# Kernel optimization log

Measured on AMD Instinct MI355X. Metric: run time of the kernel, lower is better.

## Reference

```python
import jax, jax.numpy as jnp
from jax import lax

D_MODEL = 2048
BATCH = 4
SEQ = 8192
DEPTH = 1

GRID_W = 64
CTX_LEN = 256
NH_A = 8
DK_A = 128
DV_A = 256
QK_A = NH_A * DK_A
V_A = NH_A * DV_A
CONV_W = 3
CHUNK = 64
M_INIT = -1e30
NH_B = 16
NKV_B = 4
HD_B = 128
Q_B = NH_B * HD_B
KV_B = NKV_B * HD_B
ROT_HALF = HD_B // 2
ROPE_THETA = 10000.0
Q_BLOCK = 128
EPS = 1e-6
ALPHA = (2 * DEPTH) ** 0.25
BETA = (8 * DEPTH) ** -0.25
KV_WIDTHS = (2 * QK_A, V_A, 4 * NH_A, KV_B, KV_B)
N_KV = 2 * QK_A + V_A + 4 * NH_A + 2 * KV_B
OUT_WIDTHS = (V_A, V_A, Q_B, Q_B, 2 * D_MODEL)
N_IN = N_KV + 2 * V_A + 2 * Q_B + 2 * D_MODEL


def _split(p, widths, start=0):
    outs = []
    off = start
    for w in widths:
        outs.append(p[..., off:off + w])
        off += w
    return outs


def layer_norm(x, w=None, b=None):
    xf = x.astype(jnp.float32)
    mu = xf.mean(-1, keepdims=True)
    var = jnp.mean(jnp.square(xf - mu), -1, keepdims=True)
    y = (xf - mu) * lax.rsqrt(var + EPS)
    if w is not None:
        y = y * w.astype(jnp.float32) + b.astype(jnp.float32)
    return y.astype(x.dtype)


def rms_norm(x, w):
    xf = x.astype(jnp.float32)
    y = xf * lax.rsqrt(jnp.mean(jnp.square(xf), -1, keepdims=True) + EPS)
    return (y * w.astype(jnp.float32)).astype(x.dtype)


def dwconv_centred(x, w, b):
    T = x.shape[1]
    pad = CONV_W // 2
    xp = jnp.pad(x, ((0, 0), (pad, CONV_W - 1 - pad), (0, 0)))
    y = b
    for j in range(CONV_W):
        y = y + xp[:, j:j + T] * w[j]
    return y


def rope_tables(n):
    rows_n = n // GRID_W
    row = jnp.repeat(jnp.arange(rows_n), GRID_W).astype(jnp.float32)
    col = jnp.tile(jnp.arange(GRID_W), rows_n).astype(jnp.float32)
    inv = ROPE_THETA ** (-jnp.arange(0, ROT_HALF, 2, dtype=jnp.float32) / ROT_HALF)
    ang_r = row[:, None] * inv[None]
    ang_c = col[:, None] * inv[None]
    return (jnp.cos(ang_r), jnp.sin(ang_r), jnp.cos(ang_c), jnp.sin(ang_c))


def _rot(xh, cos, sin):
    h = xh.shape[-1] // 2
    x1, x2 = xh[..., :h], xh[..., h:]
    cos = cos[None, :, None, :]
    sin = sin[None, :, None, :]
    return jnp.concatenate([x1 * cos - x2 * sin, x1 * sin + x2 * cos], axis=-1)


def apply_rope_2d(x, rope):
    cr, sr, cc, sc = rope
    xf = x.astype(jnp.float32)
    y = jnp.concatenate([_rot(xf[..., :ROT_HALF], cr, sr),
                         _rot(xf[..., ROT_HALF:], cc, sc)], axis=-1)
    return y.astype(x.dtype)


def zero_state(b):
    return (jnp.zeros((b, NH_A, DV_A, DK_A), jnp.float32),
            jnp.zeros((b, NH_A, DK_A), jnp.float32),
            jnp.full((b, NH_A), M_INIT, jnp.float32))


def mlstm_chunked(q, k, v, log_i, log_f, state):
    B, T, H, _ = q.shape
    nc = T // CHUNK

    def to_chunks(a):
        a = a.reshape((B, nc, CHUNK, H) + a.shape[3:])
        return jnp.moveaxis(a, (1, 3), (0, 2))

    tril = jnp.tril(jnp.ones((CHUNK, CHUNK), bool))

    def step(carry, xs):
        C0, n0, m0 = carry
        qc, kc, vc, ic, fc = xs
        b = jnp.cumsum(fc, axis=-1)
        d = jnp.where(tril, b[..., :, None] - b[..., None, :] + ic[..., None, :], -jnp.inf)
        m_inter = b + m0[..., None]
        m = jnp.maximum(m_inter, d.max(-1))
        w = jnp.exp(d - m[..., None])
        a = jnp.exp(m_inter - m)
        s = jnp.einsum('bhjd,bhsd->bhjs', qc, kc) * w
        num = (a[..., None] * jnp.einsum('bhvd,bhjd->bhjv', C0, qc)
               + jnp.einsum('bhjs,bhsv->bhjv', s, vc))
        den = a * jnp.einsum('bhd,bhjd->bhj', n0, qc) + s.sum(-1)
        h = num / jnp.maximum(jnp.abs(den), jnp.exp(-m))[..., None]
        m_end = m[..., -1]
        w_end = jnp.exp(b[..., -1:] - b + ic - m_end[..., None])
        a_end = a[..., -1]
        C = a_end[..., None, None] * C0 + jnp.einsum('bhs,bhsv,bhsd->bhvd', w_end, vc, kc)
        n = a_end[..., None] * n0 + jnp.einsum('bhs,bhsd->bhd', w_end, kc)
        return (C, n, m_end), h

    xs = tuple(to_chunks(a) for a in (q, k, v, log_i, log_f))
    state, h = lax.scan(step, state, xs)
    h = jnp.moveaxis(h, (0, 2), (1, 3)).reshape(B, T, H, v.shape[-1])
    return h, state


def mlstm_final_state(k, v, log_i, log_f):
    b = jnp.cumsum(log_f, axis=1)
    g = b[:, -1:] - b + log_i
    m = g.max(axis=1)
    w = jnp.exp(g - m[:, None])
    C = jnp.einsum('bth,bthv,bthd->bhvd', w, v, k)
    n = jnp.einsum('bth,bthd->bhd', w, k)
    return (C, n, m)


def _flip(*arrs):
    return [jnp.flip(a, axis=1) for a in arrs]


def mlstm_inputs(qk_pre, v_a, if_a, conv_w, conv_b, b_if):
    B, T = v_a.shape[:2]
    qk = jax.nn.silu(dwconv_centred(qk_pre, conv_w, conv_b)).astype(jnp.float32)
    q = qk[..., :QK_A].reshape(B, T, NH_A, DK_A)
    k = qk[..., QK_A:].reshape(B, T, NH_A, DK_A) * (DK_A ** -0.5)
    v = v_a.astype(jnp.float32).reshape(B, T, NH_A, DV_A)
    gt = (if_a + b_if).astype(jnp.float32).reshape(B, T, 4, NH_A)
    fwd = (gt[:, :, 0], jax.nn.log_sigmoid(gt[:, :, 1]))
    bwd = (gt[:, :, 2], jax.nn.log_sigmoid(gt[:, :, 3]))
    return q, k, v, fwd, bwd


def attn_kv(k_b, v_b, k_norm_w, rope):
    B, T = k_b.shape[:2]
    k = rms_norm(k_b.reshape(B, T, NKV_B, HD_B), k_norm_w)
    if rope is not None:
        k = apply_rope_2d(k, rope)
    return k, v_b.reshape(B, T, NKV_B, HD_B)


def attend_blocks(q, k_all, v_all):
    B, S = q.shape[:2]
    G = NH_B // NKV_B
    nb = S // Q_BLOCK
    qb = q.reshape(B, nb, Q_BLOCK, NKV_B, G, HD_B).transpose(1, 0, 2, 3, 4, 5)
    scale = HD_B ** -0.5

    def one(qblk):
        s = jnp.einsum('bqkgd,btkd->bkgqt', qblk, k_all).astype(jnp.float32) * scale
        p = jax.nn.softmax(s, axis=-1).astype(v_all.dtype)
        return jnp.einsum('bkgqt,btkd->bqkgd', p, v_all)

    o = lax.map(one, qb)
    return o.transpose(1, 0, 2, 3, 4, 5).reshape(B, S, Q_B)


def branch_merge(h_a, o_attn, o_a, z_a, z_b, g_logits, mh_norm_w, w_ba, w_bb, w_out):
    B, T = h_a.shape[:2]
    h = rms_norm(h_a, mh_norm_w.reshape(NH_A, DV_A)).reshape(B, T, V_A)
    y_a = (jax.nn.sigmoid(o_a) * h * jax.nn.silu(z_a)) @ w_ba
    y_b = (o_attn * jax.nn.silu(z_b)) @ w_bb
    g_a, g_b = jnp.split(g_logits, 2, axis=-1)
    return (jax.nn.sigmoid(g_a) * y_a + jax.nn.sigmoid(g_b) * y_b) @ w_out


def trunk_layer(x, ctx, c, c_ctx, rope, w_mod, b_mod, w_in, b_if, conv_w, conv_b,
                mh_norm_w, q_norm_w, k_norm_w, w_ba, w_bb, w_out, ln_w, ln_b, update_ctx):
    B, S = x.shape[:2]
    T_c = ctx.shape[1]
    shift, scale, gate = [m[:, None, :] for m in jnp.split(jax.nn.silu(c) @ w_mod + b_mod, 3, axis=-1)]
    shift_c, scale_c, gate_c = jnp.split(jax.nn.silu(c_ctx) @ w_mod + b_mod, 3, axis=-1)
    u = layer_norm(x) * (1 + scale) + shift
    u_c = layer_norm(ctx) * (1 + scale_c) + shift_c
    p = u @ w_in
    p_c = u_c @ (w_in if update_ctx else w_in[:, :N_KV])

    qk_c, va_c, if_c, kb_c, vb_c = _split(p_c, KV_WIDTHS)
    qc, kc, vc, gf_c, gb_c = mlstm_inputs(qk_c, va_c, if_c, conv_w, conv_b, b_if)
    k_bc, v_bc = attn_kv(kb_c, vb_c, k_norm_w, None)
    if update_ctx:
        h_cf, st_f = mlstm_chunked(qc, kc, vc, *gf_c, zero_state(B))
        h_cb, st_b = mlstm_chunked(*_flip(qc, kc, vc, *gb_c), zero_state(B))
        h_c = (h_cf + jnp.flip(h_cb, axis=1)).astype(ctx.dtype)
        o_ac, z_ac, q_bc, z_bc, g_c = _split(p_c, OUT_WIDTHS, N_KV)
        q_bc = rms_norm(q_bc.reshape(B, T_c, NH_B, HD_B), q_norm_w)
        o_attn_c = attend_blocks(q_bc, k_bc, v_bc)
        out_c = branch_merge(h_c, o_attn_c, o_ac, z_ac, z_bc, g_c, mh_norm_w, w_ba, w_bb, w_out)
        ctx_new = layer_norm(ALPHA * ctx + gate_c * out_c, ln_w, ln_b)
    else:
        st_f = mlstm_final_state(kc, vc, *gf_c)
        st_b = mlstm_final_state(*_flip(kc, vc, *gb_c))
        ctx_new = ctx

    qk_l, va_l, if_l, kb_l, vb_l = _split(p, KV_WIDTHS)
    o_a, z_a, q_b, z_b, g_l = _split(p, OUT_WIDTHS, N_KV)
    ql, kl, vl, gf_l, gb_l = mlstm_inputs(qk_l, va_l, if_l, conv_w, conv_b, b_if)
    h_f, _ = mlstm_chunked(ql, kl, vl, *gf_l, st_f)
    h_b, _ = mlstm_chunked(*_flip(ql, kl, vl, *gb_l), st_b)
    h_l = (h_f + jnp.flip(h_b, axis=1)).astype(x.dtype)

    q_l = apply_rope_2d(rms_norm(q_b.reshape(B, S, NH_B, HD_B), q_norm_w), rope)
    k_bl, v_bl = attn_kv(kb_l, vb_l, k_norm_w, rope)
    k_all = jnp.concatenate([k_bc, k_bl], axis=1)
    v_all = jnp.concatenate([v_bc, v_bl], axis=1)
    o_attn = attend_blocks(q_l, k_all, v_all)

    out = branch_merge(h_l, o_attn, o_a, z_a, z_b, g_l, mh_norm_w, w_ba, w_bb, w_out)
    x_new = layer_norm(ALPHA * x + gate * out, ln_w, ln_b)
    return x_new, ctx_new


def setup_inputs(seed: int = 0) -> dict:
    key = jax.random.key(seed)
    ks = jax.random.split(key, 20)
    D = D_MODEL
    nrm = jax.random.normal
    b_if_i = 0.1 * nrm(ks[8], (DEPTH, 2, 1, NH_A))
    b_if_f = 3.0 + 0.5 * nrm(ks[9], (DEPTH, 2, 1, NH_A))
    b_if = jnp.concatenate([b_if_i, b_if_f], axis=2).reshape(DEPTH, 4 * NH_A)
    return {
# ... rest of the reference not shown
```

## Files before the change

### kernel.hip

```cpp
#include <hip/hip_runtime.h>
#include <hip/hip_cooperative_groups.h>
#include <cstdio>
#include <cstdint>
namespace cg = cooperative_groups;

constexpr int DM = 2048, NB = 4, SEQ = 8192, CTXL = 256;
constexpr int M_TOK = NB * SEQ, M_CTX = NB * CTXL, M_ALL = M_TOK + M_CTX;
constexpr int SKV = CTXL + SEQ;
constexpr int N_IN = 17440, N1P = 17664;
constexpr float LN_EPS = 1e-6f;
constexpr float ALPHA_DN = 1.189207115002721f;
constexpr int LDS_BYTES = 132 * 1024;

constexpr size_t SZ_W2 = (size_t)2048 * 2048 * 2;
constexpr size_t SZ_ALL = (size_t)M_ALL * 2048 * 2;
constexpr size_t SZ_TOK = (size_t)M_TOK * 2048 * 2;
constexpr size_t SZ_KV = (size_t)NB * SKV * 512 * 2;
constexpr size_t OFF_WT_BA = 0, OFF_WT_BB = SZ_W2, OFF_WT_OUT = 2 * SZ_W2;
constexpr size_t OFF_MOD = 3 * SZ_W2;
constexpr size_t OFF_ROPE = OFF_MOD + 131072;
constexpr size_t OFF_U = OFF_ROPE + 32768;
constexpr size_t OFF_QAKA = OFF_U;
constexpr size_t OFF_QKPRE = OFF_U + SZ_ALL;
constexpr size_t OFF_HF = OFF_QKPRE, OFF_MERGED = OFF_QKPRE;
// ... 463 lines not shown
  }
}

namespace att {
constexpr int D = 128, NW = 8, QBLK = 32, KVBLK = 64;
constexpr float SCALE = 0.088388347648318440f;
constexpr float THR = 8.f;
constexpr int LDQ = 2048, LDK = 512;
constexpr size_t SHM_V = KVBLK * D * 2, SHM_K = KVBLK * D * 2, SHM_ATTN = 2 * SHM_V + 2 * SHM_K + NW * 64 * 4;
#define KSWZ(row, colB) ((row) * 256 + ((colB) ^ (((row) & 7) << 4)))
#define SBAR() __builtin_amdgcn_sched_barrier(0)
__device__ __forceinline__ int crow(int r, int hi) { return (r & 3) + 8 * (r >> 2) + 4 * hi; }
__device__ __forceinline__ unsigned cvtpk(float lo, float hi) { unsigned r; asm volatile("v_cvt_pk_bf16_f32 %0, %1, %2" : "=v"(r) : "v"(lo), "v"(hi)); return r; }
__device__ __forceinline__ void partialSM(f32x16& p0, f32x16& p1, float& m_reg, float& mn, float& alpha) {
  constexpr float C = SCALE * 1.4426950408889634f;
  float pmax = p0[0]; for (int r = 1; r < 16; ++r) pmax = fmaxf(pmax, p0[r]); for (int r = 0; r < 16; ++r) pmax = fmaxf(pmax, p1[r]);
  { auto rr = __builtin_amdgcn_permlane32_swap(__float_as_uint(pmax), __float_as_uint(pmax), false, false);
    pmax = fmaxf(__uint_as_float(rr[0]), __uint_as_float(rr[1])); }
  if (__builtin_expect(__all(pmax - m_reg <= THR / SCALE), 1)) { mn = m_reg; alpha = 1.f; }
  else { mn = fmaxf(m_reg, pmax); alpha = __builtin_amdgcn_exp2f((m_reg - mn) * C); m_reg = mn; }
  float mnC = -mn * C;
  for (int r = 0; r < 16; ++r) p0[r] = fmaf(p0[r], C, mnC); for (int r = 0; r < 16; ++r) p1[r] = fmaf(p1[r], C, mnC);
  for (int r = 0; r < 16; ++r) p0[r] = __builtin_amdgcn_exp2f(p0[r]);
}
__device__ __forceinline__ void finishSM(f32x16& p0, f32x16& p1, float alpha, float& l_reg, bf16x8& pa0, bf16x8& pa1, bf16x8& pa2, bf16x8& pa3) {
  for (int r = 0; r < 16; ++r) p1[r] = __builtin_amdgcn_exp2f(p1[r]);
  float ps = 0; for (int r = 0; r < 16; ++r) ps += p0[r]; for (int r = 0; r < 16; ++r) ps += p1[r];
  { auto rr = __builtin_amdgcn_permlane32_swap(__float_as_uint(ps), __float_as_uint(ps), false, false);
    ps = __uint_as_float(rr[0]) + __uint_as_float(rr[1]); }
  l_reg = l_reg * alpha + ps;
#define PK4(P, BASE, OUT) do { unsigned a0 = cvtpk(P[BASE + 0], P[BASE + 1]), a1 = cvtpk(P[BASE + 2], P[BASE + 3]);   \
    unsigned b0 = cvtpk(P[BASE + 4], P[BASE + 5]), b1 = cvtpk(P[BASE + 6], P[BASE + 7]);                              \
    auto r0 = __builtin_amdgcn_permlane32_swap(a0, b0, false, false); auto r1 = __builtin_amdgcn_permlane32_swap(a1, b1, false, false); \
    u32x4 w = {r0[0], r1[0], r0[1], r1[1]}; OUT = *reinterpret_cast<bf16x8*>(&w); } while (0)
  PK4(p0, 0, pa0); PK4(p0, 8, pa1); PK4(p1, 0, pa2); PK4(p1, 8, pa3);
#undef PK4
}
__device__ __forceinline__ void qkt(f32x16& p0, f32x16& p1, const char* Ks, const bf16x8* qr, int r32, int hi) {
  p0 = f32x16{}; p1 = f32x16{};
  for (int d0 = 0; d0 < 8; ++d0) { int cb = (d0 * 16 + hi * 8) * 2;
    bf16x8 b0 = *reinterpret_cast<const bf16x8*>(Ks + KSWZ(r32, cb));
    bf16x8 b1 = *reinterpret_cast<const bf16x8*>(Ks + KSWZ(32 + r32, cb));
    p0 = __builtin_amdgcn_mfma_f32_32x32x16_bf16(b0, qr[d0], p0, 0, 0, 0);
    p1 = __builtin_amdgcn_mfma_f32_32x32x16_bf16(b1, qr[d0], p1, 0, 0, 0); }
}
__device__ __forceinline__ int v_st(int k, int c) { const int kk = (k & ~0xC) | ((k & 4) << 1) | ((k & 8) >> 1); return ((kk >> 3) * 4 + (c >> 5)) * 512 + ((kk & 7) * 32 + (c & 31)) * 2; }
__device__ __forceinline__ int v_rd_base(int lane) { return ((lane & 3) << 3) | (((lane >> 2) & 3) << 6) | (((lane >> 4) & 1) << 5) | (((lane >> 5) & 1) << 8); }
constexpr int v_rd_off(int d0, int ks, int half) { return d0 * 512 + ks * 4096 + half * 2048; }
template <int OFF> __device__ __forceinline__ s16x4 tr_read(int vb) {
  s16x4 r; asm volatile("ds_read_b64_tr_b16 %0, %1 offset:%2" : "=&v"(r) : "v"(vb), "i"(OFF) : "memory"); return r;
}
#define PKLH(L, H) (bf16x8){L[0], L[1], L[2], L[3], H[0], H[1], H[2], H[3]}
template <int D0> __device__ __forceinline__ void pv_one(f32x16& od, int vb, bf16x8 pa0, bf16x8 pa1, bf16x8 pa2, bf16x8 pa3) {
  const s16x4 l0 = tr_read<v_rd_off(D0, 0, 0)>(vb), h0 = tr_read<v_rd_off(D0, 0, 1)>(vb), l1 = tr_read<v_rd_off(D0, 1, 0)>(vb), h1 = tr_read<v_rd_off(D0, 1, 1)>(vb);
  const s16x4 l2 = tr_read<v_rd_off(D0, 2, 0)>(vb), h2 = tr_read<v_rd_off(D0, 2, 1)>(vb), l3 = tr_read<v_rd_off(D0, 3, 0)>(vb), h3 = tr_read<v_rd_off(D0, 3, 1)>(vb);
  asm volatile("s_waitcnt lgkmcnt(0)" ::: "memory"); SBAR();
  od = __builtin_amdgcn_mfma_f32_32x32x16_bf16(pa0, PKLH(l0, h0), od, 0, 0, 0);
  od = __builtin_amdgcn_mfma_f32_32x32x16_bf16(pa1, PKLH(l1, h1), od, 0, 0, 0);
  od = __builtin_amdgcn_mfma_f32_32x32x16_bf16(pa2, PKLH(l2, h2), od, 0, 0, 0);
  od = __builtin_amdgcn_mfma_f32_32x32x16_bf16(pa3, PKLH(l3, h3), od, 0, 0, 0);
}
__device__ __forceinline__ void pv_d0(f32x16* o, int vb, bf16x8 pa0, bf16x8 pa1, bf16x8 pa2, bf16x8 pa3) {
  pv_one<0>(o[0], vb, pa0, pa1, pa2, pa3); pv_one<1>(o[1], vb, pa0, pa1, pa2, pa3); pv_one<2>(o[2], vb, pa0, pa1, pa2, pa3); pv_one<3>(o[3], vb, pa0, pa1, pa2, pa3);
}
__device__ __forceinline__ void attn_dense_body(bf16_t* __restrict__ Qb, const bf16_t* __restrict__ Kh, const bf16_t* __restrict__ Vh, int seq, char* lds) {
  int tid_l = threadIdx.x; asm volatile("" : "+v"(tid_l)); const int tid = tid_l, wid = tid >> 6, lane = tid & 63, r32 = lane & 31, hi = lane >> 5;
  char* V_lds = lds; char* K_lds = lds + 2 * SHM_V;
  float* wsf = (float*)(lds + 2 * SHM_V + 2 * SHM_K) + wid * 64; float* li_l = wsf; float* al_l = wsf + 32;
  float m_reg = -1e30f, l_reg = 0; f32x16 o[4] = {}; bf16x8 qr[8];
  const bf16_t* Qw = Qb + (long)(wid * QBLK + r32) * LDQ + hi * 8;
#pragma unroll
  for (int d0 = 0; d0 < 8; ++d0) qr[d0] = *reinterpret_cast<const bf16x8*>(Qw + d0 * 16);
  const int sr = tid >> 4, sc = (tid & 15) * 8, vst0 = v_st(sr, sc), vst1 = v_st(32 + sr, sc);
  const int vb0 = (int)(uintptr_t)V_lds + v_rd_base(lane);
  struct { bf16x8 vs0, vs1, ks0, ks1; } sr_[1];
#define SLOAD(i, k0) do { sr_[i].vs0 = *reinterpret_cast<const bf16x8*>(&Vh[(long)((k0) + sr) * LDK + sc]); sr_[i].vs1 = *reinterpret_cast<const bf16x8*>(&Vh[(long)((k0) + 32 + sr) * LDK + sc]); \
    sr_[i].ks0 = *reinterpret_cast<const bf16x8*>(&Kh[(long)((k0) + sr) * LDK + sc]); sr_[i].ks1 = *reinterpret_cast<const bf16x8*>(&Kh[(long)((k0) + 32 + sr) * LDK + sc]); } while (0)
#define SWRITE(b, i) do { *(bf16x8*)(V_lds + (b) * SHM_V + vst0) = sr_[i].vs0;          \
    *(bf16x8*)(V_lds + (b) * SHM_V + vst1) = sr_[i].vs1; int kc = sc * 2;               \
    *(bf16x8*)(K_lds + (b) * SHM_K + KSWZ(sr, kc)) = sr_[i].ks0;                       \
    *(bf16x8*)(K_lds + (b) * SHM_K + KSWZ(32 + sr, kc)) = sr_[i].ks1; } while (0)
#define SWAIT() asm volatile("s_waitcnt vmcnt(0)" ::: "memory")
#define RESC(a) do { if (__any((a) < 1.f)) { if (hi == 0) al_l[r32] = (a); asm volatile("s_waitcnt lgkmcnt(0)" ::: "memory"); \
    for (int d = 0; d < 4; ++d) for (int r = 0; r < 16; ++r) o[d][r] *= al_l[crow(r, hi)]; } } while (0)
  f32x16 pA0, pA1, pB0, pB1; float mnA, mnB, alA, alB; bf16x8 pa0, pa1, pa2, pa3; const int NT = seq / KVBLK;
  constexpr int SE = 0, SO = 0;
  SLOAD(SE, 0); asm volatile("s_waitcnt vmcnt(0)" ::: "memory"); SWRITE(0, SE); __syncthreads();
  qkt(pA0, pA1, K_lds, qr, r32, hi); partialSM(pA0, pA1, m_reg, mnA, alA);
  SLOAD(SO, KVBLK);
  SWAIT(); SWRITE(1, SO); __syncthreads();
  for (int j = 1; j + 1 < NT; j += 2) {
    SBAR(); qkt(pB0, pB1, K_lds + SHM_K, qr, r32, hi);
    finishSM(pA0, pA1, alA, l_reg, pa0, pa1, pa2, pa3); SBAR();
    SLOAD(SO, (j + 1) * KVBLK); SBAR();
    pv_d0(o, vb0, pa0, pa1, pa2, pa3); partialSM(pB0, pB1, m_reg, mnB, alB);
    __syncthreads(); SWAIT(); SWRITE(0, SE);
    RESC(alB); __syncthreads();
    SBAR(); qkt(pA0, pA1, K_lds, qr, r32, hi);
    finishSM(pB0, pB1, alB, l_reg, pa0, pa1, pa2, pa3); SBAR();
    SLOAD(SE, (j + 2) * KVBLK); SBAR();
    pv_d0(o, vb0 + (int)SHM_V, pa0, pa1, pa2, pa3); partialSM(pA0, pA1, m_reg, mnA, alA);
    __syncthreads(); SWAIT(); SWRITE(1, SO);
    RESC(alA); __syncthreads();
  }
  SBAR(); qkt(pB0, pB1, K_lds + SHM_K, qr, r32, hi);
  finishSM(pA0, pA1, alA, l_reg, pa0, pa1, pa2, pa3); SBAR();
  pv_d0(o, vb0, pa0, pa1, pa2, pa3); partialSM(pB0, pB1, m_reg, mnB, alB);
  __syncthreads(); RESC(alB);
  finishSM(pB0, pB1, alB, l_reg, pa0, pa1, pa2, pa3); SBAR();
  pv_d0(o, vb0 + (int)SHM_V, pa0, pa1, pa2, pa3);
  if (hi == 0) li_l[r32] = l_reg; asm volatile("s_waitcnt lgkmcnt(0)" ::: "memory");
  float rli[16];
#pragma unroll
  for (int r = 0; r < 16; ++r) rli[r] = __builtin_amdgcn_rcpf(li_l[crow(r, hi)]);
  bf16_t* qo = Qb + (long)(wid * QBLK + 4 * hi) * LDQ + r32; const bf16_t* zo = qo + (long)((OFF_ZB - OFF_QB) / 2);
  unsigned short zz[64];
#pragma unroll
  for (int r = 0; r < 16; ++r) { const int ro = ((r & 3) + 8 * (r >> 2)) * LDQ;
    zz[4 * r] = zo[ro]; zz[4 * r + 1] = zo[ro + 32]; zz[4 * r + 2] = zo[ro + 64]; zz[4 * r + 3] = zo[ro + 96]; }
  asm volatile("" ::: "memory");
#pragma unroll
  for (int r = 0; r < 16; ++r) { const int ro = ((r & 3) + 8 * (r >> 2)) * LDQ;
    const float v0 = o[0][r] * rli[r] * bf2f(zz[4 * r]), v1 = o[1][r] * rli[r] * bf2f(zz[4 * r + 1]), v2 = o[2][r] * rli[r] * bf2f(zz[4 * r + 2]), v3 = o[3][r] * rli[r] * bf2f(zz[4 * r + 3]);
    qo[ro] = (bf16_t)(cvtpk(v0, v0) & 0xffffu); qo[ro + 32] = (bf16_t)(cvtpk(v1, v1) & 0xffffu); qo[ro + 64] = (bf16_t)(cvtpk(v2, v2) & 0xffffu); qo[ro + 96] = (bf16_t)(cvtpk(v3, v3) & 0xffffu); }
#undef SLOAD
#undef SWRITE
#undef SWAIT
#undef RESC
}
}

namespace ml {
using att::crow; using att::cvtpk; using att::v_st; using att::v_rd_base; using att::v_rd_off; using att::tr_read;
constexpr int O_QS = 0, O_KS = 17408, O_C0 = 34816, O_KTR = 69632, O_VTR = 86016, O_VW = 102400, O_SP = 118784, O_F = 128000;
constexpr int NCH = 132;
template <int KS> __device__ __forceinline__ bf16x8 trfrag(int vb) {
  const s16x4 l = tr_read<v_rd_off(0, KS, 0)>(vb), h = tr_read<v_rd_off(0, KS, 1)>(vb);
  asm volatile("s_waitcnt lgkmcnt(0)" ::: "memory"); SBAR();
  return PKLH(l, h);
}
__device__ __forceinline__ bf16x8 scale_frag(bf16x8 v, const float* we) {
  const u32x4 w = *reinterpret_cast<const u32x4*>(&v); float f[8]; unpack8(w, f);
  const float4 s0 = *(const float4*)we, s1 = *(const float4*)(we + 4);
  f[0] *= s0.x; f[1] *= s0.y; f[2] *= s0.z; f[3] *= s0.w; f[4] *= s1.x; f[5] *= s1.y; f[6] *= s1.z; f[7] *= s1.w;
  const u32x4 o = pack8(f); return *reinterpret_cast<const bf16x8*>(&o);
}
__device__ __forceinline__ int chunk_row0(int c, int b, bool rev) {
  if (!rev) return c < 4 ? M_TOK + b * CTXL + 64 * c : b * SEQ + 64 * (c - 4);
  return c < 4 ? M_TOK + b * CTXL + 64 * (3 - c) : b * SEQ + 64 * (131 - c);
}
__device__ __forceinline__ void gate_scan(float gi, float gf, float bi, float bfb, float& m0, float* S, int lane, int jn) {
  const float li = gi + bi, xf = gf + bfb; const float lf = fminf(xf, 0.f) - __logf(1.0f + __expf(-fabsf(xf)));
  float bb = lf;
#pragma unroll
  for (int o = 1; o < 64; o <<= 1) { const float t = __shfl_up(bb, o); if (lane >= o) bb += t; }
  const float g = li - bb; float cm = g;
#pragma unroll
  for (int o = 1; o < 64; o <<= 1) { const float t = __shfl_up(cm, o); if (lane >= o) cm = fmaxf(cm, t); }
  const float Mx = fmaxf(m0, cm), m = bb + Mx, a = __expf(m0 - Mx), em = __expf(-m);
  const float bL = __shfl(bb, 63), ML = __shfl(Mx, 63), aend = __shfl(a, 63);
  S[jn] = g; S[64 + jn] = Mx; S[128 + jn] = a; S[192 + jn] = em; S[256 + jn] = __expf(g - ML); if (lane == 0) S[320] = aend;
  m0 = bL + ML;
}
__device__ void mlstm_scan(const Params& p, char* lds, int item) {
  int tid_l = threadIdx.x; asm volatile("" : "+v"(tid_l)); const int tid = tid_l, wid = __builtin_amdgcn_readfirstlane(tid >> 6), lane = tid & 63, r32 = lane & 31, hi = lane >> 5;
  const int dir = item & 1, vs = (item >> 1) & 1, bh = item >> 2, b = bh >> 3, h = bh & 7;
  const bool rev = dir != 0, flip = !rev;
  const bf16_t* QK = (const bf16_t*)(p.ws + OFF_QAKA); const bf16_t* VA = (const bf16_t*)(p.ws + OFF_VA); const float* GT = (const float*)(p.ws + OFF_GATES);
  bf16_t* H = (bf16_t*)(p.ws + (rev ? OFF_HB : OFF_HF));
  float* F = (float*)(lds + O_F); float *NQ = F + 768, *RS = F + 832, *N0 = F + 960;
  for (int i = tid; i < 128 * 272 / 4; i += 512) ((unsigned*)(lds + O_C0))[i] = 0u;
  if (tid < 128) N0[tid] = 0.f;
  f32x16 cacc0 = {}, cacc1 = {}; f32x16 acc1 = {}; float nreg = 0.f, m0 = -1e30f;
  const float bi = p.in[7][dir * 16 + h], bfb = p.in[7][dir * 16 + 8 + h];
  const int qrow0 = tid >> 4, qc = (tid & 15) * 8;
  const int jnat = 63 - lane, jg = flip ? lane : jnat;
  bf16x8 q0, q1, k0, k1, v0, v1; float gi1 = 0.f, gf1 = 0.f;
  u32x2 hw0 = {0u, 0u}, hw1 = {0u, 0u}, hw2 = {0u, 0u}, hw3 = {0u, 0u}; bf16_t* hpend = nullptr;
  { const int R0 = chunk_row0(0, b, rev); const bf16_t* qp = QK + (size_t)(R0 + qrow0) * 2048 + h * 128 + qc; const bf16_t* vp = VA + (size_t)(R0 + qrow0) * 2048 + h * 256 + vs * 128 + qc;
    q0 = *(const bf16x8*)qp; q1 = *(const bf16x8*)(qp + 32 * 2048); k0 = *(const bf16x8*)(qp + 1024); k1 = *(const bf16x8*)(qp + 1024 + 32 * 2048);
    v0 = *(const bf16x8*)vp; v1 = *(const bf16x8*)(vp + 32 * 2048);
    if (wid == 0) { const float g0i = GT[(size_t)(R0 + jg) * 32 + dir * 16 + h], g0f = GT[(size_t)(R0 + jg) * 32 + dir * 16 + 8 + h];
      const int R1 = chunk_row0(1, b, rev); gi1 = GT[(size_t)(R1 + jg) * 32 + dir * 16 + h]; gf1 = GT[(size_t)(R1 + jg) * 32 + dir * 16 + 8 + h];
      gate_scan(g0i, g0f, bi, bfb, m0, F, lane, jnat); } }
  const int w4 = wid & 3, t_hi = w4 >> 1, t_lo = w4 & 1;
  const int vt = wid >> 1, jt = wid & 1;
  for (int c = 0; c < NCH; ++c) {
    const int R0 = chunk_row0(c, b, rev); const bool isctx = c < 4;
    float* S = F + (c & 1) * 384; float *G = S, *MX = S + 64, *A = S + 128, *EM = S + 192, *WE = S + 256;
    __syncthreads();
    { const int ra = flip ? 63 - qrow0 : qrow0, rb = flip ? 31 - qrow0 : qrow0 + 32;
    *(bf16x8*)(lds + O_QS + ra * 272 + qc * 2) = q0; *(bf16x8*)(lds + O_QS + rb * 272 + qc * 2) = q1;
    *(bf16x8*)(lds + O_KS + ra * 272 + qc * 2) = k0; *(bf16x8*)(lds + O_KS + rb * 272 + qc * 2) = k1;
    *(bf16x8*)(lds + O_KTR + v_st(ra, qc)) = k0; *(bf16x8*)(lds + O_KTR + v_st(rb, qc)) = k1;
    *(bf16x8*)(lds + O_VTR + v_st(ra, qc)) = v0; *(bf16x8*)(lds + O_VTR + v_st(rb, qc)) = v1;
    { const float wa = WE[ra], wb = WE[rb]; float f[8];
      unpack8(*reinterpret_cast<const u32x4*>(&v0), f);
#pragma unroll
      for (int e = 0; e < 8; ++e) f[e] *= wa;
      *(u32x4*)(lds + O_VW + v_st(ra, qc)) = pack8(f);
      unpack8(*reinterpret_cast<const u32x4*>(&v1), f);
#pragma unroll
      for (int e = 0; e < 8; ++e) f[e] *= wb;
      *(u32x4*)(lds + O_VW + v_st(rb, qc)) = pack8(f); } }
    if (hpend) { *(u32x2*)(hpend) = hw0; *(u32x2*)(hpend + 8) = hw1; *(u32x2*)(hpend + 16) = hw2; *(u32x2*)(hpend + 24) = hw3; hpend = nullptr; }
    if (c + 1 < NCH) { const int R1 = chunk_row0(c + 1, b, rev); const bf16_t* qp = QK + (size_t)(R1 + qrow0) * 2048 + h * 128 + qc; const bf16_t* vp = VA + (size_t)(R1 + qrow0) * 2048 + h * 256 + vs * 128 + qc;
      q0 = *(const bf16x8*)qp; q1 = *(const bf16x8*)(qp + 32 * 2048); k0 = *(const bf16x8*)(qp + 1024); k1 = *(const bf16x8*)(qp + 1024 + 32 * 2048);
      v0 = *(const bf16x8*)vp; v1 = *(const bf16x8*)(vp + 32 * 2048); }
    __syncthreads();
    if (wid < 4) {
      f32x16 pS = {};
      const char* ka = lds + O_KS + (32 * t_hi + r32) * 272 + hi * 16; const char* qb = lds + O_QS + (32 * t_lo + r32) * 272 + hi * 16;
#pragma unroll
      for (int d0 = 0; d0 < 8; ++d0) pS = __builtin_amdgcn_mfma_f32_32x32x16_bf16(*(const bf16x8*)(ka + d0 * 32), *(const bf16x8*)(qb + d0 * 32), pS, 0, 0, 0);
      const int j = 32 * t_lo + r32; const float mxj = MX[j]; float ps = 0.f;
#pragma unroll
      for (int r = 0; r < 16; ++r) { const int s = 32 * t_hi + crow(r, hi); const bool ok = (s >= j);
        const float arg = ok ? (G[s] - mxj) : -1e30f; const float wv = __builtin_amdgcn_exp2f(arg * 1.4426950408889634f); pS[r] *= wv; ps += pS[r]; }
      ps += __shfl_xor(ps, 32); if (hi == 0) RS[t_hi * 64 + j] = ps;
#pragma unroll
      for (int g4 = 0; g4 < 4; ++g4) { u32x2 w; w.x = cvtpk(pS[4 * g4], pS[4 * g4 + 1]); w.y = cvtpk(pS[4 * g4 + 2], pS[4 * g4 + 3]);
        *(u32x2*)(lds + O_SP + j * 144 + (32 * t_hi + 8 * g4 + 4 * hi) * 2) = w; }
    } else {
      const int t4 = tid - 256, jq = t4 >> 2, part = t4 & 3; float sum = 0.f;
      const char* qrow = lds + O_QS + jq * 272 + part * 64;
#pragma unroll
      for (int i = 0; i < 4; ++i) { float f[8]; unpack8(*(const u32x4*)(qrow + 16 * i), f);
#pragma unroll
        for (int e = 0; e < 8; ++e) sum += f[e] * N0[part * 32 + 8 * i + e]; }
      sum += __shfl_xor(sum, 1); sum += __shfl_xor(sum, 2); if (part == 0) NQ[jq] = sum;
    }
    { acc1 = f32x16{};
      const char* ca = lds + O_C0 + (32 * vt + r32) * 272 + hi * 16; const char* qb = lds + O_QS + (32 * jt + r32) * 272 + hi * 16;
#pragma unroll
      for (int d0 = 0; d0 < 8; ++d0) acc1 = __builtin_amdgcn_mfma_f32_32x32x16_bf16(*(const bf16x8*)(ca + d0 * 32), *(const bf16x8*)(qb + d0 * 32), acc1, 0, 0, 0); }
    __syncthreads();
    const float aend = S[320];
    if (wid == 0 && c + 1 < NCH) { gate_scan(gi1, gf1, bi, bfb, m0, F + ((c + 1) & 1) * 384, lane, jnat);
      if (c + 2 < NCH) { const int R2 = chunk_row0(c + 2, b, rev); gi1 = GT[(size_t)(R2 + jg) * 32 + dir * 16 + h]; gf1 = GT[(size_t)(R2 + jg) * 32 + dir * 16 + 8 + h]; } }
    {
      f32x16 acc2 = {};
      const int vbv = (int)(uintptr_t)(lds + O_VTR) + v_rd_base(lane) + vt * 512;
      const char* sb = lds + O_SP + (32 * jt + r32) * 144 + hi * 16;
      const s16x4 l0 = tr_read<v_rd_off(0, 0, 0)>(vbv), h0 = tr_read<v_rd_off(0, 0, 1)>(vbv), l1 = tr_read<v_rd_off(0, 1, 0)>(vbv), h1 = tr_read<v_rd_off(0, 1, 1)>(vbv);
      const s16x4 l2 = tr_read<v_rd_off(0, 2, 0)>(vbv), h2 = tr_read<v_rd_off(0, 2, 1)>(vbv), l3 = tr_read<v_rd_off(0, 3, 0)>(vbv), h3 = tr_read<v_rd_off(0, 3, 1)>(vbv);
      const bf16x8 s0 = *(const bf16x8*)(sb), s1 = *(const bf16x8*)(sb + 32), s2 = *(const bf16x8*)(sb + 64), s3 = *(const bf16x8*)(sb + 96);
      asm volatile("s_waitcnt lgkmcnt(0)" ::: "memory"); SBAR();
      acc2 = __builtin_amdgcn_mfma_f32_32x32x16_bf16(PKLH(l0, h0), s0, acc2, 0, 0, 0);
      acc2 = __builtin_amdgcn_mfma_f32_32x32x16_bf16(PKLH(l1, h1), s1, acc2, 0, 0, 0);
      acc2 = __builtin_amdgcn_mfma_f32_32x32x16_bf16(PKLH(l2, h2), s2, acc2, 0, 0, 0);
      acc2 = __builtin_amdgcn_mfma_f32_32x32x16_bf16(PKLH(l3, h3), s3, acc2, 0, 0, 0);
      const int j = 32 * jt + r32; const float aj = A[j]; const float den = aj * NQ[j] + RS[j] + RS[64 + j];
      const float inv = 1.0f / fmaxf(fabsf(den), EM[j]);
      if (!isctx) { hpend = H + (size_t)(R0 + (flip ? 63 - j : j)) * 2048 + h * 256 + vs * 128 + 32 * vt + 4 * hi;
#define HPK(g4) (u32x2){cvtpk((aj * acc1[4 * g4] + acc2[4 * g4]) * inv, (aj * acc1[4 * g4 + 1] + acc2[4 * g4 + 1]) * inv), cvtpk((aj * acc1[4 * g4 + 2] + acc2[4 * g4 + 2]) * inv, (aj * acc1[4 * g4 + 3] + acc2[4 * g4 + 3]) * inv)}
        hw0 = HPK(0); hw1 = HPK(1); hw2 = HPK(2); hw3 = HPK(3);
#undef HPK
      }
    }
    if (wid == 2 || wid == 3) { const int d = tid - 128; float s = 0.f;
#pragma unroll 8
      for (int si = 0; si < 64; ++si) s += WE[si] * bf2f(*(const bf16_t*)(lds + O_KS + si * 272 + d * 2));
      nreg = aend * nreg + s; N0[d] = nreg; }
    { const int dt = wid & 3, vp2 = (wid >> 2) * 2;
      const int kb = (int)(uintptr_t)(lds + O_KTR) + v_rd_base(lane) + dt * 512;
      const int vb2 = (int)(uintptr_t)(lds + O_VW) + v_rd_base(lane) + vp2 * 512;
      const s16x4 kl0 = tr_read<v_rd_off(0, 0, 0)>(kb), kh0 = tr_read<v_rd_off(0, 0, 1)>(kb), kl1 = tr_read<v_rd_off(0, 1, 0)>(kb), kh1 = tr_read<v_rd_off(0, 1, 1)>(kb);
      const s16x4 kl2 = tr_read<v_rd_off(0, 2, 0)>(kb), kh2 = tr_read<v_rd_off(0, 2, 1)>(kb), kl3 = tr_read<v_rd_off(0, 3, 0)>(kb), kh3 = tr_read<v_rd_off(0, 3, 1)>(kb);
      const s16x4 vl0 = tr_read<v_rd_off(0, 0, 0)>(vb2), vh0 = tr_read<v_rd_off(0, 0, 1)>(vb2), vl1 = tr_read<v_rd_off(0, 1, 0)>(vb2), vh1 = tr_read<v_rd_off(0, 1, 1)>(vb2);
      const s16x4 vl2 = tr_read<v_rd_off(0, 2, 0)>(vb2), vh2 = tr_read<v_rd_off(0, 2, 1)>(vb2), vl3 = tr_read<v_rd_off(0, 3, 0)>(vb2), vh3 = tr_read<v_rd_off(0, 3, 1)>(vb2);
      const s16x4 wl0 = tr_read<v_rd_off(1, 0, 0)>(vb2), wh0 = tr_read<v_rd_off(1, 0, 1)>(vb2), wl1 = tr_read<v_rd_off(1, 1, 0)>(vb2), wh1 = tr_read<v_rd_off(1, 1, 1)>(vb2);
      const s16x4 wl2 = tr_read<v_rd_off(1, 2, 0)>(vb2), wh2 = tr_read<v_rd_off(1, 2, 1)>(vb2), wl3 = tr_read<v_rd_off(1, 3, 0)>(vb2), wh3 = tr_read<v_rd_off(1, 3, 1)>(vb2);
      asm volatile("s_waitcnt lgkmcnt(0)" ::: "memory"); SBAR();
#pragma unroll
      for (int r = 0; r < 16; ++r) { cacc0[r] *= aend; cacc1[r] *= aend; }
      const bf16x8 ka0 = PKLH(kl0, kh0), ka1 = PKLH(kl1, kh1), ka2 = PKLH(kl2, kh2), ka3 = PKLH(kl3, kh3);
      cacc0 = __builtin_amdgcn_mfma_f32_32x32x16_bf16(ka0, PKLH(vl0, vh0), cacc0, 0, 0, 0);
      cacc1 = __builtin_amdgcn_mfma_f32_32x32x16_bf16(ka0, PKLH(wl0, wh0), cacc1, 0, 0, 0);
      cacc0 = __builtin_amdgcn_mfma_f32_32x32x16_bf16(ka1, PKLH(vl1, vh1), cacc0, 0, 0, 0);
      cacc1 = __builtin_amdgcn_mfma_f32_32x32x16_bf16(ka1, PKLH(wl1, wh1), cacc1, 0, 0, 0);
      cacc0 = __builtin_amdgcn_mfma_f32_32x32x16_bf16(ka2, PKLH(vl2, vh2), cacc0, 0, 0, 0);
      cacc1 = __builtin_amdgcn_mfma_f32_32x32x16_bf16(ka2, PKLH(wl2, wh2), cacc1, 0, 0, 0);
      cacc0 = __builtin_amdgcn_mfma_f32_32x32x16_bf16(ka3, PKLH(vl3, vh3), cacc0, 0, 0, 0);
      cacc1 = __builtin_amdgcn_mfma_f32_32x32x16_bf16(ka3, PKLH(wl3, wh3), cacc1, 0, 0, 0);
#pragma unroll
      for (int g4 = 0; g4 < 4; ++g4) { u32x2 w; w.x = cvtpk(cacc0[4 * g4], cacc0[4 * g4 + 1]); w.y = cvtpk(cacc0[4 * g4 + 2], cacc0[4 * g4 + 3]);
        *(u32x2*)(lds + O_C0 + (32 * vp2 + r32) * 272 + (32 * dt + 8 * g4 + 4 * hi) * 2) = w;
        u32x2 x; x.x = cvtpk(cacc1[4 * g4], cacc1[4 * g4 + 1]); x.y = cvtpk(cacc1[4 * g4 + 2], cacc1[4 * g4 + 3]);
        *(u32x2*)(lds + O_C0 + (32 * vp2 + 32 + r32) * 272 + (32 * dt + 8 * g4 + 4 * hi) * 2) = x; }
    }
  }
  if (hpend) { *(u32x2*)(hpend) = hw0; *(u32x2*)(hpend + 8) = hw1; *(u32x2*)(hpend + 16) = hw2; *(u32x2*)(hpend + 24) = hw3; }
  __syncthreads();
}
}

__device__ void phase4_mixers(const Params& p, char* lds) {
  bf16_t* QB = (bf16_t*)(p.ws + OFF_QB);
  const bf16_t* KA = (const bf16_t*)(p.ws + OFF_KALL); const bf16_t* VAl = (const bf16_t*)(p.ws + OFF_VALL);
  const bool sched = gridDim.x == 256; const int bx = blockIdx.x;
  for (int item = bx; item < 128; item += gridDim.x) ml::mlstm_scan(p, lds, item);
  const int nslots = sched ? 9 : (2048 + (int)gridDim.x - 1) / (int)gridDim.x;
  for (int sl = (sched && bx < 128) ? 2 : 0; sl < nslots; ++sl) {
    int i;
    if (sched) i = sl < 2 ? sl * 128 + (bx - 128) : 256 + (sl - 2) * 256 + (bx < 128 ? 128 + bx : bx - 128);
    else { i = sl * (int)gridDim.x + bx; if (i >= 2048) break; }
    const int g = i >> 7, b = g >> 2, kvh = g & 3, hq = kvh * 4 + ((i >> 5) & 3), qb = i & 31;
    const size_t qoff = (size_t)(b * SEQ + qb * 256) * 2048 + hq * 128, koff = (size_t)b * SKV * 512 + kvh * 128;
    att::attn_dense_body(QB + qoff, KA + koff, VAl + koff, SKV, lds);
    __syncthreads();
  }
}

#define GRID_SYNC() do { asm volatile("s_waitcnt vmcnt(0) lgkmcnt(0)" ::: "memory"); grid.sync(); } while (0)
__global__ void __launch_bounds__(512, 2) fwd_megakernel(Params p) {
  extern __shared__ __attribute__((aligned(16))) unsigned char lds[];
  cg::grid_group grid = cg::this_grid();
  unsigned char* ws = p.ws;
  PG8_LAS unsigned char* lds3 = (PG8_LAS unsigned char*)lds;
  phase0_prep(p, lds);
  GRID_SYNC();
  phase1_ln_mod(p);
  GRID_SYNC();
  { pg8::Gemm g{(const bf16_t*)(ws + OFF_U), (const bf16_t*)(ws + OFF_WT_IN), M_ALL, N1P, 2048}; InProjOrder S; S.init((int)gridDim.x, (int)blockIdx.x);
    Epi1 E{ws, (unsigned char*)p.out}; pg8::gemm_phase<Epi1, InProjOrder>(lds3, g, S, E); }
  GRID_SYNC();
  phase3_elem(p);
  GRID_SYNC();
  phase4_mixers(p, (char*)lds);
  GRID_SYNC();
  phase5_gate(p);
  GRID_SYNC();
  { pg8::Gemm g{(const bf16_t*)(ws + OFF_OZ), (const bf16_t*)(ws + OFF_WT_BA), M_TOK, 2048, 2048}; pg8::StaticOrder S; S.init(M_TOK, 2048, (int)gridDim.x, (int)blockIdx.x);
    Epi2a E{(bf16_t*)(ws + OFF_TMP), (const bf16_t*)p.out}; pg8::gemm_phase<Epi2a, pg8::StaticOrder>(lds3, g, S, E); }
  __syncthreads();
  { pg8::Gemm g{(const bf16_t*)(ws + OFF_QB), (const bf16_t*)(ws + OFF_WT_BB), M_TOK, 2048, 2048}; pg8::StaticOrder S; S.init(M_TOK, 2048, (int)gridDim.x, (int)blockIdx.x);
    Epi2b E{(const bf16_t*)(ws + OFF_TMP), (const bf16_t*)p.out + (size_t)M_TOK * 2048, (bf16_t*)(ws + OFF_MERGED)}; pg8::gemm_phase<Epi2b, pg8::StaticOrder>(lds3, g, S, E); }
  GRID_SYNC();
  { pg8::Gemm g{(const bf16_t*)(ws + OFF_MERGED), (const bf16_t*)(ws + OFF_WT_OUT), M_TOK, 2048, 2048}; pg8::StaticOrder S; S.init(M_TOK, 2048, (int)gridDim.x, (int)blockIdx.x);
    Epi3 E{p.in[0], (const float*)(ws + OFF_MOD), p.out}; pg8::gemm_phase<Epi3, pg8::StaticOrder>(lds3, g, S, E); }
  GRID_SYNC();
  phase8_final_ln(p);
}

extern "C" void kernel_launch(void* const* d_in, const int* in_sizes, int n_in, void* d_out, int out_size, void* d_ws, size_t ws_size, hipStream_t stream) {
  static int grid_blocks = 0;
  if (!grid_blocks) {
    if (n_in != 18 || out_size != M_TOK * DM || ws_size < WS_END) { fprintf(stderr, "kernel_launch: unexpected shapes (n_in %d out %d ws %zu need %zu)\n", n_in, out_size, ws_size, (size_t)WS_END); grid_blocks = -1; return; }
    int dev = 0, cus = 0, per_cu = 0;
    (void)hipGetDevice(&dev);
    (void)hipDeviceGetAttribute(&cus, hipDeviceAttributeMultiprocessorCount, dev);
    (void)hipFuncSetAttribute((const void*)fwd_megakernel, hipFuncAttributeMaxDynamicSharedMemorySize, LDS_BYTES);
    (void)hipOccupancyMaxActiveBlocksPerMultiprocessor(&per_cu, fwd_megakernel, 512, LDS_BYTES);
    if (per_cu < 1) per_cu = 1;
    grid_blocks = cus * per_cu;
  }
  if (grid_blocks < 0) return;
  Params p{};
  for (int i = 0; i < 18; ++i) p.in[i] = (const float*)d_in[i];
  p.out = (float*)d_out; p.ws = (unsigned char*)d_ws;
  void* args[] = {&p};
  hipError_t e = hipLaunchCooperativeKernel((void*)fwd_megakernel, dim3(grid_blocks), dim3(512), args, LDS_BYTES, stream);
  if (e != hipSuccess) fprintf(stderr, "cooperative launch failed: %s (grid %d)\n", hipGetErrorString(e), grid_blocks);
}
```

Baseline: 7.068 ms.

## Use DPP scans in mLSTM gate scan and split normalizer reduction across waves

The 64-lane prefix sum and prefix max in gate_scan now use DPP row shifts and row broadcasts instead of shfl_up loops, and the final lane reads use readlane. The per-chunk normalizer sum over 64 keys was done by two waves only; it is now split across all 512 threads as partial sums in LDS, combined in the next iteration. Gate loads for the following chunk are staged through LDS earlier in the loop. The aim is to shorten the serial wave-0 gate scan and the two-wave normalizer work on the per-chunk critical path, at the cost of extra LDS traffic and deferred-update bookkeeping.

```diff
diff --git a/kernel.hip b/kernel.hip
--- a/kernel.hip
+++ b/kernel.hip
@@ -639,13 +639,15 @@
 __device__ __forceinline__ void gate_scan(float gi, float gf, float bi, float bfb, float& m0, float* S, int lane, int jn) {
   const float li = gi + bi, xf = gf + bfb; const float lf = fminf(xf, 0.f) - __logf(1.0f + __expf(-fabsf(xf)));
   float bb = lf;
-#pragma unroll
-  for (int o = 1; o < 64; o <<= 1) { const float t = __shfl_up(bb, o); if (lane >= o) bb += t; }
-  const float g = li - bb; float cm = g;
-#pragma unroll
-  for (int o = 1; o < 64; o <<= 1) { const float t = __shfl_up(cm, o); if (lane >= o) cm = fmaxf(cm, t); }
+#define DPP_F(x, old, ctrl, rmask, bc) __int_as_float(__builtin_amdgcn_update_dpp(__float_as_int(old), __float_as_int(x), ctrl, rmask, 0xf, bc))
+  bb += DPP_F(bb, 0.f, 0x111, 0xf, true); bb += DPP_F(bb, 0.f, 0x112, 0xf, true); bb += DPP_F(bb, 0.f, 0x114, 0xf, true); bb += DPP_F(bb, 0.f, 0x118, 0xf, true);
+  bb += DPP_F(bb, 0.f, 0x142, 0xa, true); bb += DPP_F(bb, 0.f, 0x143, 0xc, true);
+  const float g = li - bb; float cm = g; const float NI = -3.0e38f;
+  cm = fmaxf(cm, DPP_F(cm, NI, 0x111, 0xf, false)); cm = fmaxf(cm, DPP_F(cm, NI, 0x112, 0xf, false)); cm = fmaxf(cm, DPP_F(cm, NI, 0x114, 0xf, false)); cm = fmaxf(cm, DPP_F(cm, NI, 0x118, 0xf, false));
+  cm = fmaxf(cm, DPP_F(cm, NI, 0x142, 0xa, false)); cm = fmaxf(cm, DPP_F(cm, NI, 0x143, 0xc, false));
+#undef DPP_F
   const float Mx = fmaxf(m0, cm), m = bb + Mx, a = __expf(m0 - Mx), em = __expf(-m);
-  const float bL = __shfl(bb, 63), ML = __shfl(Mx, 63), aend = __shfl(a, 63);
+  const float bL = __int_as_float(__builtin_amdgcn_readlane(__float_as_int(bb), 63)), ML = __int_as_float(__builtin_amdgcn_readlane(__float_as_int(Mx), 63)), aend = __int_as_float(__builtin_amdgcn_readlane(__float_as_int(a), 63));
   S[jn] = g; S[64 + jn] = Mx; S[128 + jn] = a; S[192 + jn] = em; S[256 + jn] = __expf(g - ML); if (lane == 0) S[320] = aend;
   m0 = bL + ML;
 }
@@ -655,10 +657,10 @@
   const bool rev = dir != 0, flip = !rev;
   const bf16_t* QK = (const bf16_t*)(p.ws + OFF_QAKA); const bf16_t* VA = (const bf16_t*)(p.ws + OFF_VA); const float* GT = (const float*)(p.ws + OFF_GATES);
   bf16_t* H = (bf16_t*)(p.ws + (rev ? OFF_HB : OFF_HF));
-  float* F = (float*)(lds + O_F); float *NQ = F + 768, *RS = F + 832, *N0 = F + 960;
+  float* F = (float*)(lds + O_F); float *NQ = F + 768, *RS = F + 832, *N0 = F + 960, *GSL = F + 1088, *PN = F + 1216;
   for (int i = tid; i < 128 * 272 / 4; i += 512) ((unsigned*)(lds + O_C0))[i] = 0u;
   if (tid < 128) N0[tid] = 0.f;
-  f32x16 cacc0 = {}, cacc1 = {}; f32x16 acc1 = {}; float nreg = 0.f, m0 = -1e30f;
+  f32x16 cacc0 = {}, cacc1 = {}; f32x16 acc1 = {}; float nreg = 0.f, m0 = -1e30f, aend_prev = 0.f; bool npend = false;
   const float bi = p.in[7][dir * 16 + h], bfb = p.in[7][dir * 16 + 8 + h];
   const int qrow0 = tid >> 4, qc = (tid & 15) * 8;
   const int jnat = 63 - lane, jg = flip ? lane : jnat;
@@ -691,6 +693,10 @@
       for (int e = 0; e < 8; ++e) f[e] *= wb;
       *(u32x4*)(lds + O_VW + v_st(rb, qc)) = pack8(f); } }
     if (hpend) { *(u32x2*)(hpend) = hw0; *(u32x2*)(hpend + 8) = hw1; *(u32x2*)(hpend + 16) = hw2; *(u32x2*)(hpend + 24) = hw3; hpend = nullptr; }
+    if (npend && tid < 128) { nreg = aend_prev * nreg + ((PN[tid] + PN[128 + tid]) + (PN[256 + tid] + PN[384 + tid])); N0[tid] = nreg; }
+    npend = true;
+    if (wid == 0) { GSL[lane] = gi1; GSL[64 + lane] = gf1;
+      if (c + 2 < NCH) { const int R2 = chunk_row0(c + 2, b, rev); gi1 = GT[(size_t)(R2 + jg) * 32 + dir * 16 + h]; gf1 = GT[(size_t)(R2 + jg) * 32 + dir * 16 + 8 + h]; } }
     if (c + 1 < NCH) { const int R1 = chunk_row0(c + 1, b, rev); const bf16_t* qp = QK + (size_t)(R1 + qrow0) * 2048 + h * 128 + qc; const bf16_t* vp = VA + (size_t)(R1 + qrow0) * 2048 + h * 256 + vs * 128 + qc;
       q0 = *(const bf16x8*)qp; q1 = *(const bf16x8*)(qp + 32 * 2048); k0 = *(const bf16x8*)(qp + 1024); k1 = *(const bf16x8*)(qp + 1024 + 32 * 2048);
       v0 = *(const bf16x8*)vp; v1 = *(const bf16x8*)(vp + 32 * 2048); }
@@ -723,8 +729,7 @@
       for (int d0 = 0; d0 < 8; ++d0) acc1 = __builtin_amdgcn_mfma_f32_32x32x16_bf16(*(const bf16x8*)(ca + d0 * 32), *(const bf16x8*)(qb + d0 * 32), acc1, 0, 0, 0); }
     __syncthreads();
     const float aend = S[320];
-    if (wid == 0 && c + 1 < NCH) { gate_scan(gi1, gf1, bi, bfb, m0, F + ((c + 1) & 1) * 384, lane, jnat);
-      if (c + 2 < NCH) { const int R2 = chunk_row0(c + 2, b, rev); gi1 = GT[(size_t)(R2 + jg) * 32 + dir * 16 + h]; gf1 = GT[(size_t)(R2 + jg) * 32 + dir * 16 + 8 + h]; } }
+    if (wid == 0 && c + 1 < NCH) gate_scan(GSL[lane], GSL[64 + lane], bi, bfb, m0, F + ((c + 1) & 1) * 384, lane, jnat);
     {
       f32x16 acc2 = {};
       const int vbv = (int)(uintptr_t)(lds + O_VTR) + v_rd_base(lane) + vt * 512;
@@ -745,10 +750,11 @@
 #undef HPK
       }
     }
-    if (wid == 2 || wid == 3) { const int d = tid - 128; float s = 0.f;
-#pragma unroll 8
-      for (int si = 0; si < 64; ++si) s += WE[si] * bf2f(*(const bf16_t*)(lds + O_KS + si * 272 + d * 2));
-      nreg = aend * nreg + s; N0[d] = nreg; }
+    { const int d = tid & 127, q4 = tid >> 7; float s = 0.f;
+#pragma unroll
+      for (int si = 0; si < 16; ++si) s += WE[16 * q4 + si] * bf2f(*(const bf16_t*)(lds + O_KS + (16 * q4 + si) * 272 + d * 2));
+      PN[q4 * 128 + d] = s; }
+    aend_prev = aend;
     { const int dt = wid & 3, vp2 = (wid >> 2) * 2;
       const int kb = (int)(uintptr_t)(lds + O_KTR) + v_rd_base(lane) + dt * 512;
       const int vb2 = (int)(uintptr_t)(lds + O_VW) + v_rd_base(lane) + vp2 * 512;
```

After: 6.926 ms. -2.0%, faster.
